# Optimization experiments

Hardware: AMD Instinct MI355X
Metric: run time of the kernel (lower is better)

Reference implementation:

```python
"""Hybrid decoder block: HGRN2 gated linear recurrence and multi-head latent attention as parallel
branches merged by per-channel sigmoid gates, then a SwiGLU FFN, both sub-layers sandwich-normalised.
Sixteen learned meta tokens are prepended before the first layer and dropped from the output.

Inputs:  x (BATCH, SEQ, D_MODEL) float32 plus learned parameters (see setup_inputs).
Output:  (BATCH, SEQ, D_MODEL).
"""
import jax, jax.numpy as jnp
from jax import lax

D_MODEL = 1024
BATCH = 32
SEQ = 2048
DEPTH = 1

N_META = 16
NORM_EPS = 1e-6
HG_HEADS = 8
HG_DK = D_MODEL // HG_HEADS
HG_DV = D_MODEL // HG_HEADS
HG_WIDTH = HG_HEADS * HG_DK
HG_CHUNK = 16
MLA_HEADS = 8
QK_NOPE = 128
QK_ROPE = 64
V_HEAD = 128
Q_LORA = 256
KV_LORA = 256
ROPE_THETA = 10000.0
ATTN_BLOCK = 128
FFN_HIDDEN = ((8 * D_MODEL + 3 * 256 - 1) // (3 * 256)) * 256
IN_SIZES = (HG_WIDTH, HG_WIDTH, HG_WIDTH, HG_WIDTH,
            Q_LORA, KV_LORA, QK_ROPE,
            D_MODEL, D_MODEL)
IN_COLS = sum(IN_SIZES)


def rms_norm(x, g):
    xf = x.astype(jnp.float32)
    y = xf * lax.rsqrt(jnp.mean(xf * xf, axis=-1, keepdims=True) + NORM_EPS)
    return (y * g.astype(jnp.float32)).astype(x.dtype)


def rope_tables(length):
    pos = jnp.arange(length, dtype=jnp.float32)
    inv_freq = 1.0 / (ROPE_THETA ** (jnp.arange(0, QK_ROPE, 2, dtype=jnp.float32) / QK_ROPE))
    ang = pos[:, None] * inv_freq[None, :]
    return jnp.cos(ang), jnp.sin(ang)


def apply_rope(t, cos, sin):
    t32 = t.astype(jnp.float32)
    t1, t2 = jnp.split(t32, 2, axis=-1)
    return jnp.concatenate([t1 * cos - t2 * sin, t2 * cos + t1 * sin], axis=-1).astype(t.dtype)


def hgrn2_chunk_scan(q, k, v, logf):
    """Chunkwise S_t = diag(f_t) S_{t-1} + k_t v_t^T, o_t = S_t^T q_t. All (B, L, H, d) float32."""
    B, L, H, _ = q.shape
    n = L // HG_CHUNK

    def to_chunks(t):
        return t.reshape(B, n, HG_CHUNK, H, t.shape[-1]).transpose(1, 0, 3, 2, 4)

    xs = (to_chunks(q), to_chunks(k), to_chunks(v), to_chunks(logf))
    causal = jnp.tril(jnp.ones((HG_CHUNK, HG_CHUNK), dtype=bool))[:, :, None]

    def step(S, inp):
        qb, kb, vb, gb = inp
        b = jnp.cumsum(gb, axis=2)
        o_inter = jnp.einsum('bhtk,bhkv->bhtv', qb * jnp.exp(b), S)
        diff = b[:, :, :, None, :] - b[:, :, None, :, :]
        decay = jnp.exp(jnp.where(causal, diff, -jnp.inf))
        A = jnp.einsum('bhtsk,bhsk->bhts', decay * qb[:, :, :, None, :], kb)
        o_intra = jnp.einsum('bhts,bhsv->bhtv', A, vb)
        b_last = b[:, :, -1:, :]
        S_new = jnp.exp(b_last[:, :, 0, :])[..., None] * S + jnp.einsum(
            'bhsk,bhsv->bhkv', kb * jnp.exp(b_last - b), vb)
        return S_new, o_inter + o_intra

    S0 = jnp.zeros((B, H, q.shape[-1], v.shape[-1]), jnp.float32)
    _, ys = lax.scan(step, S0, xs)
    return ys.transpose(1, 0, 3, 2, 4).reshape(B, L, H, v.shape[-1])


def hgrn2_mixer(q, f_pre, i, g, lb, norm_g):
    B, L, _ = q.shape
    split = lambda t: t.reshape(B, L, HG_HEADS, -1).astype(jnp.float32)
    qh = jax.nn.silu(split(q))
    lbh = lb.astype(jnp.float32).reshape(HG_HEADS, HG_DK)
    fgate = lbh + (1.0 - lbh) * jax.nn.sigmoid(split(f_pre))
    o = hgrn2_chunk_scan(qh, 1.0 - fgate, split(i), jnp.log(fgate))
    o = rms_norm(o, norm_g) * jax.nn.silu(split(g))
    return o.reshape(B, L, HG_WIDTH).astype(q.dtype)


def mla_mixer(c_q, c_kv, k_pe, q_norm_g, w_q_b, kv_norm_g, w_kv_b, cos, sin):
    B, L, _ = c_q.shape
    q = (rms_norm(c_q, q_norm_g) @ w_q_b).reshape(B, L, MLA_HEADS, QK_NOPE + QK_ROPE)
    q_nope = q[..., :QK_NOPE]
    q_pe = apply_rope(q[..., QK_NOPE:], cos[:, None, :], sin[:, None, :])
    kv = (rms_norm(c_kv, kv_norm_g) @ w_kv_b).reshape(B, L, MLA_HEADS, QK_NOPE + V_HEAD)
    k_nope, v = kv[..., :QK_NOPE], kv[..., QK_NOPE:]
    k_pe = apply_rope(k_pe, cos, sin)
    scale = (QK_NOPE + QK_ROPE) ** -0.5
    bounds = [(0, N_META)] + [(N_META + s, min(N_META + s + ATTN_BLOCK, L))
                              for s in range(0, L - N_META, ATTN_BLOCK)]
    outs = []
    for start, end in bounds:
        s = (jnp.einsum('bqhd,bkhd->bhqk', q_nope[:, start:end], k_nope[:, :end])
             + jnp.einsum('bqhr,bkr->bhqk', q_pe[:, start:end], k_pe[:, :end]))
        s = s.astype(jnp.float32) * scale
        qpos = jnp.arange(start, end)[:, None]
        kpos = jnp.arange(end)[None, :]
        s = jnp.where(kpos <= qpos, s, -jnp.inf)
        p = jax.nn.softmax(s, axis=-1).astype(v.dtype)
        outs.append(jnp.einsum('bhqk,bkhd->bqhd', p, v[:, :end]))
    o = jnp.concatenate(outs, axis=1)
    return o.reshape(B, L, MLA_HEADS * V_HEAD)


def setup_inputs(seed: int = 0) -> dict:
    key = jax.random.key(seed)
    ks = jax.random.split(key, 20)
    nrm = lambda k, shape, scale: jax.random.normal(k, shape, jnp.float32) * scale
    gain = lambda k, shape: 1.0 + 0.02 * jax.random.normal(k, shape, jnp.float32)
    return {
        "x": nrm(ks[0], (BATCH, SEQ, D_MODEL), 1.0),
        "meta_tokens": nrm(ks[1], (N_META, D_MODEL), 1.0),
        "w_in": nrm(ks[2], (DEPTH, D_MODEL, IN_COLS), D_MODEL ** -0.5),
        "b_gate": nrm(ks[3], (DEPTH, 2 * D_MODEL), 0.01),
        "lb_logits": nrm(ks[4], (DEPTH + 1, HG_WIDTH), 0.1),
        "hg_norm_g": gain(ks[5], (DEPTH, HG_DV)),
        "w_hg_o": nrm(ks[6], (DEPTH, HG_WIDTH, D_MODEL), HG_WIDTH ** -0.5),
        "q_a_norm_g": gain(ks[7], (DEPTH, Q_LORA)),
        "w_q_b": nrm(ks[8], (DEPTH, Q_LORA, MLA_HEADS * (QK_NOPE + QK_ROPE)), Q_LORA ** -0.5),
        "kv_a_norm_g": gain(ks[9], (DEPTH, KV_LORA)),
        "w_kv_b": nrm(ks[10], (DEPTH, KV_LORA, MLA_HEADS * (QK_NOPE + V_HEAD)), KV_LORA ** -0.5),
        "w_mla_o": nrm(ks[11], (DEPTH, MLA_HEADS * V_HEAD, D_MODEL), (MLA_HEADS * V_HEAD) ** -0.5),
        "w_out": nrm(ks[12], (DEPTH, D_MODEL, D_MODEL), D_MODEL ** -0.5),
        "mix_pre_g": gain(ks[13], (DEPTH, D_MODEL)),
        "mix_post_g": gain(ks[14], (DEPTH, D_MODEL)),
        "ffn_pre_g": gain(ks[15], (DEPTH, D_MODEL)),
        "ffn_post_g": gain(ks[16], (DEPTH, D_MODEL)),
        "w_ffn_in": nrm(ks[17], (DEPTH, D_MODEL, 2 * FFN_HIDDEN), D_MODEL ** -0.5),
        "w_ffn_out": nrm(ks[18], (DEPTH, FFN_HIDDEN, D_MODEL), FFN_HIDDEN ** -0.5),
    }


def reference(x, meta_tokens, w_in, b_gate, lb_logits, hg_norm_g, w_hg_o, q_a_norm_g, w_q_b,
              kv_a_norm_g, w_kv_b, w_mla_o, w_out, mix_pre_g, mix_post_g, ffn_pre_g, ffn_post_g,
              w_ffn_in, w_ffn_out):
    B = x.shape[0]
    meta = jnp.broadcast_to(meta_tokens[None].astype(x.dtype), (B, N_META, D_MODEL))
    h = jnp.concatenate([meta, x], axis=1)
    L = h.shape[1]
    cos, sin = rope_tables(L)
    lower_bounds = jnp.cumsum(jax.nn.softmax(lb_logits.astype(jnp.float32), axis=0), axis=0)
    splits = []
    acc = 0
    for sz in IN_SIZES[:-2]:
        acc += sz
        splits.append(acc)
    for l in range(DEPTH):
        u = rms_norm(h, mix_pre_g[l])
        proj = u @ w_in[l]
        hq, hf, hi, hg, cq, ckv, kpe, gates = jnp.split(proj, splits, axis=-1)
        y_a = hgrn2_mixer(hq, hf, hi, hg, lower_bounds[l], hg_norm_g[l]) @ w_hg_o[l]
        y_b = mla_mixer(cq, ckv, kpe, q_a_norm_g[l], w_q_b[l], kv_a_norm_g[l], w_kv_b[l],
                        cos, sin) @ w_mla_o[l]
        gate_a, gate_b = jnp.split(jax.nn.sigmoid(gates + b_gate[l]), 2, axis=-1)
        mixed = (gate_a * y_a + gate_b * y_b) @ w_out[l]
        h = h + rms_norm(mixed, mix_post_g[l])
        u = rms_norm(h, ffn_pre_g[l])
        gt, up = jnp.split(u @ w_ffn_in[l], 2, axis=-1)
        h = h + rms_norm((jax.nn.silu(gt) * up) @ w_ffn_out[l], ffn_post_g[l])
    return h[:, N_META:, :]
```

## Files before the change

### kernel.hip

```cpp
#include <hip/hip_runtime.h>
#include <hip/hip_cooperative_groups.h>
#include <cstdio>
#include <cstdint>
namespace cg = cooperative_groups;
#define LAS __attribute__((address_space(3)))
typedef unsigned short bf16;
typedef float f32x4 __attribute__((ext_vector_type(4)));
typedef float f32x16 __attribute__((ext_vector_type(16)));
typedef short bf16x8 __attribute__((ext_vector_type(8)));
typedef short s16x4 __attribute__((ext_vector_type(4)));
typedef unsigned u32x4 __attribute__((ext_vector_type(4)));
typedef unsigned u32x2 __attribute__((ext_vector_type(2)));
constexpr int DM = 1024, NBATCH = 32, SEQ = 2048, MR = NBATCH * SEQ, NMETA = 16, MP = MR + 256;
constexpr int FFH = 2816, N_IN = 6912, NWAVES = 8, NTHREADS = 512;
constexpr float EPS = 1e-6f;
constexpr size_t MiB = 1u << 20;
constexpr size_t WS_SSQ = 0;
constexpr size_t WS_ROPE = 2 * MiB;
constexpr size_t WS_W = 4 * MiB;
constexpr size_t W_IN = WS_W, W_FIN = W_IN + (size_t)N_IN * DM * 2, W_FOUT = W_FIN + (size_t)2 * FFH * DM * 2, W_HGO = W_FOUT + (size_t)DM * FFH * 2,
                 W_MLAO = W_HGO + 2 * MiB, W_OUT = W_MLAO + 2 * MiB, W_QB = W_OUT + 2 * MiB, W_KVB = W_QB + (size_t)1536 * 256 * 2, W_END = W_KVB + (size_t)2048 * 256 * 2;
static_assert(W_END <= 48 * MiB, "weights");
constexpr size_t RSZ = 129 * MiB;
constexpr size_t WS_R0 = 48 * MiB, WS_R1 = WS_R0 + RSZ, WS_R2 = WS_R1 + RSZ, WS_R3 = WS_R2 + RSZ, WS_R4 = WS_R3 + RSZ, WS_R5 = WS_R4 + RSZ;
constexpr size_t WS_CQ = WS_R5 + RSZ, WS_CKV = WS_CQ + 33 * MiB, WS_KPE = WS_CKV + 33 * MiB, WS_PART = WS_KPE + 9 * MiB, WS_END = WS_PART + 12 * MiB;
constexpr size_t PART_Q = WS_PART, PART_KV = WS_PART + 2 * MiB, PART_1 = WS_PART + 4 * MiB, PART_2 = WS_PART + 8 * MiB;
static_assert((size_t)MP * DM * 2 <= RSZ && (size_t)MP * 256 * 2 <= 33 * MiB && (size_t)MP * 64 * 2 <= 9 * MiB && (size_t)MR * FFH * 2 <= 3 * RSZ, "ws map");
constexpr int LDS_BYTES = 147456, XB_LDS_OFF = 147456 - 256;
constexpr size_t WS_BAR = WS_SSQ + 1536 * 1024, WS_BAR_BYTES = 16384;

namespace pg8 {
#define PG8_LAS __attribute__((address_space(3)))
typedef unsigned short bf16_t;
typedef short bf16x8 __attribute__((ext_vector_type(8)));
typedef float f32x4 __attribute__((ext_vector_type(4)));
typedef unsigned u32x4 __attribute__((ext_vector_type(4)));
constexpr int BM = 256, BK = 64, HALF = 128, HTB = HALF * BK * 2  , STAGE_BYTES = 8 * HTB, NXCD = 8, WGM = 8;

__host__ __device__ __forceinline__ int lds_byte(int r, int c) { const int st = (r >> 4) * 2 + (c >> 5), rr = r & 15, cc = c & 31, ob = rr * 64 + cc * 2; return st * 1024 + (ob ^ (((ob >> 9) & 1) << 5)); }
__host__ __device__ __forceinline__ void stage_rc(int b, int& R, int& C) { const int st = b / 1024, sb = b % 1024, swz = sb ^ (((sb >> 9) & 1) << 5); R = (st >> 1) * 16 + swz / 64; C = (st & 1) * 32 + (swz % 64) / 2; }
__host__ __device__ __forceinline__ int perm32(int rho) { const int n = rho >> 4, i = rho & 15; return 8 * (i >> 2) + 4 * n + (i & 3); }

struct Unit { int pm, pn, sel; };
struct Gemm { const bf16_t* A; const bf16_t* Bt; int M, N, K; const bf16_t* A2; const bf16_t* Bt2; };

struct StaticOrder {
    int nM, nN, nwg, G, c;
    __host__ __device__ void init(int M, int N, int G_, int c_) { nM = M / BM; nN = N / BM; nwg = nM * nN; G = G_; c = c_; }
    __host__ __device__ bool next(int i, Unit& u) const {
        const long L = (long)i * G + c; if (L >= nwg) return false;
        int wgid = (int)L; { const int q = nwg / NXCD, r = nwg % NXCD, xcd = wgid % NXCD, off = wgid / NXCD; wgid = (xcd < r ? xcd * (q + 1) : r * (q + 1) + (xcd - r) * q) + off; }
        const int nig = WGM * nN, gid = wgid / nig, fm = gid * WGM, gsz = (nM - fm) < WGM ? (nM - fm) : WGM;
        u.pm = fm + ((wgid % nig) % gsz); u.pn = (wgid % nig) / gsz; u.sel = 0; return true;
    }
    __device__ __forceinline__ void a_ready(const Unit&) const {}
    __device__ __forceinline__ void done(const Unit&) const {}
};

typedef float cvt_f32x2 __attribute__((ext_vector_type(2))); typedef __bf16 cvt_bf16x2 __attribute__((ext_vector_type(2)));
__device__ __forceinline__ unsigned cvt_pk_bf16(float lo, float hi) { const cvt_f32x2 v = {lo, hi}; const cvt_bf16x2 b = __builtin_convertvector(v, cvt_bf16x2); return __builtin_bit_cast(unsigned, b); }
__device__ __forceinline__ u32x4 pack8(const f32x4 a, const f32x4 b) { u32x4 w; w.x = cvt_pk_bf16(a[0], a[1]); w.y = cvt_pk_bf16(a[2], a[3]); w.z = cvt_pk_bf16(b[0], b[1]); w.w = cvt_pk_bf16(b[2], b[3]); return w; }
__device__ __forceinline__ void unpack8(const u32x4 w, f32x4& a, f32x4& b) {
    a[0] = __uint_as_float(w.x << 16); a[1] = __uint_as_float(w.x & 0xffff0000u); a[2] = __uint_as_float(w.y << 16); a[3] = __uint_as_float(w.y & 0xffff0000u);
    b[0] = __uint_as_float(w.z << 16); b[1] = __uint_as_float(w.z & 0xffff0000u); b[2] = __uint_as_float(w.w << 16); b[3] = __uint_as_float(w.w & 0xffff0000u); }
__device__ __forceinline__ float sigm(float x) { return __builtin_amdgcn_rcpf(1.0f + __builtin_amdgcn_exp2f(x * -1.4426950408889634f)); }
__device__ __forceinline__ float sigm_new(float x) { return __builtin_amdgcn_rcpf(1.0f + __builtin_amdgcn_exp2f(x * -1.4426950408889634f)); }
__device__ __forceinline__ f32x4 sigm4_new(const f32x4 v) { f32x4 o; o[0] = sigm_new(v[0]); o[1] = sigm_new(v[1]); o[2] = sigm_new(v[2]); o[3] = sigm_new(v[3]); return o; }
__device__ __forceinline__ f32x4 silu4_new(const f32x4 v) { return v * sigm4_new(v); }
__device__ __forceinline__ f32x4 sigm4(const f32x4 v) { f32x4 o; o[0] = sigm(v[0]); o[1] = sigm(v[1]); o[2] = sigm(v[2]); o[3] = sigm(v[3]); return o; }
__device__ __forceinline__ f32x4 silu4(const f32x4 v) { return v * sigm4(v); }
constexpr int EP_MR = 65536;
constexpr float EP_EPS = 1e-6f;
__device__ __forceinline__ int pos_of_row(int r) { return r < EP_MR ? 16 + (r & 2047) : ((r - EP_MR) < 16 ? (r - EP_MR) : 0); }
__device__ __forceinline__ void rope4(f32x4& a, f32x4& b, const float* cs4) {
    const f32x4 t0 = ((const f32x4*)cs4)[0], t1 = ((const f32x4*)cs4)[1];
    const f32x4 c = {t0[0], t0[2], t1[0], t1[2]}, s = {t0[1], t0[3], t1[1], t1[3]};
    const f32x4 na = a * c - b * s, nb = b * c + a * s; a = na; b = nb;
}
__device__ __forceinline__ void rope8(f32x4& a0, f32x4& a1, f32x4& b0, f32x4& b1, const float* cs, int pos, int i0) {
    const float* t = cs + ((size_t)pos * 32 + i0) * 2;
    rope4(a0, b0, t); asm volatile("" ::: "memory"); rope4(a1, b1, t + 8);
}
#define EPI_ROWLOOP _Pragma("unroll") for (int ai = 0; ai < 2; ++ai) _Pragma("unroll") for (int m = 0; m < 4; ++m)

struct EpiInProj {
    static constexpr bool PERM = true, AFTER_DRAIN = false;
    bf16_t *HQ, *HF, *HI, *HG, *CQ, *CKV, *GATES, *KPE; float* ssq_q; float* ssq_kv; const float* b_gate; const float* ropecs;
    __device__ __forceinline__ void operator()(const f32x4 (&acc)[2][2][4][2], const Unit& u, int wr, int wc, int fr, int fq) const {
        const int pn = u.pn, row0 = u.pm * BM + wr * 64 + fr, cl = wc * 32 + 8 * fq;
        if (pn < 16) {
            bf16_t* base = pn < 4 ? HQ : pn < 8 ? HF : pn < 12 ? HI : HG; const bool act = (pn < 4) || (pn >= 12);
            const int col0 = (pn & 3) * 256 + cl;
            EPI_ROWLOOP { bf16_t* rowp = base + (size_t)(row0 + ai * HALF + m * 16) * 1024 + col0;
#pragma unroll
                for (int bj = 0; bj < 2; ++bj) { f32x4 v0 = acc[ai][bj][m][0], v1 = acc[ai][bj][m][1]; if (act) { v0 = silu4(v0); v1 = silu4(v1); }
                    *(u32x4*)(rowp + bj * HALF) = pack8(v0, v1); } }
        } else if (pn < 18) {
            bf16_t* base = pn == 16 ? CQ : CKV; float* part = pn == 16 ? ssq_q : ssq_kv;
            EPI_ROWLOOP { const int r = row0 + ai * HALF + m * 16; bf16_t* rowp = base + (size_t)r * 256 + cl; float s = 0.f;
#pragma unroll
                for (int bj = 0; bj < 2; ++bj) { const f32x4 v0 = acc[ai][bj][m][0], v1 = acc[ai][bj][m][1];
                    s += (v0[0] * v0[0] + v0[1] * v0[1]) + (v0[2] * v0[2] + v0[3] * v0[3]) + (v1[0] * v1[0] + v1[1] * v1[1]) + (v1[2] * v1[2] + v1[3] * v1[3]);
                    *(u32x4*)(rowp + bj * HALF) = pack8(v0, v1); }
                s += __shfl_xor(s, 16); s += __shfl_xor(s, 32);
                if (fq == 0) part[(size_t)r * 4 + wc] = s; }
        } else if (pn < 26) {
            if (u.pm * BM >= EP_MR) return;
            const int gc = (pn - 18) * 256 + cl;
            f32x4 bv[2][2];
#pragma unroll
            for (int bj = 0; bj < 2; ++bj) { bv[bj][0] = *(const f32x4*)(b_gate + gc + bj * HALF); bv[bj][1] = *(const f32x4*)(b_gate + gc + bj * HALF + 4); }
// ... 288 lines not shown
                  for (int j = 0; j < 4; ++j) v[q][j] = *(const f32x4*)(src + 4 * lane + 256 * j); } }
#pragma unroll
          for (int q = 0; q < 2; ++q) { const int rq = r + q * NGW; if (rq >= MP) break;
              u32x2* o8 = (u32x2*)(U + (size_t)rq * DM) + lane; float s = 0.f;
#pragma unroll
              for (int j = 0; j < 4; ++j) s += (v[q][j][0] * v[q][j][0] + v[q][j][1] * v[q][j][1]) + (v[q][j][2] * v[q][j][2] + v[q][j][3] * v[q][j][3]);
              const float rstd = __builtin_amdgcn_rsqf(wave_sum(s) * (1.0f / DM) + EPS);
#pragma unroll
              for (int j = 0; j < 4; ++j) { const f32x4 w = v[q][j] * rstd * gg[j]; o8[64 * j] = (u32x2){cvtpk(w[0], w[1]), cvtpk(w[2], w[3])}; } } } }
}

__device__ __forceinline__ void scan_phase(const Params& p, LAS unsigned char* lds) {
    const bf16* HQ = (const bf16*)(p.ws + WS_R1); const bf16* HF = (const bf16*)(p.ws + WS_R2); bf16* HIO = (bf16*)(p.ws + WS_R3); const bf16* HG = (const bf16*)(p.ws + WS_R4);
    LAS float* fS = (LAS float*)lds; LAS float* kS = fS + 2048; LAS float* qS = kS + 2048; LAS float* vS = qS + 2048; LAS float* gS = vS + 2048; LAS float* oP = gS + 2048;
    int tid_ = threadIdx.x; asm volatile("" : "+v"(tid_));
    const int tid = tid_, v = tid & 127, kq = tid >> 7, ls = tid >> 5, lk = (tid & 31) * 4;
    for (int item = blockIdx.x; item < NBATCH * 8; item += gridDim.x) {
        const int b = item >> 3, h = item & 7;
        float lbv[4], gn[4];
#pragma unroll
        for (int e = 0; e < 4; ++e) { const float l0 = p.lb_logits[h * 128 + lk + e], l1 = p.lb_logits[1024 + h * 128 + lk + e]; lbv[e] = 1.0f / (1.0f + __expf(l1 - l0)); gn[e] = p.hg_norm_g[lk + e]; }
        float S[32];
#pragma unroll
        for (int j = 0; j < 32; ++j) S[j] = 0.f;
        u32x2 rq, rf, ri, rg;
        { const size_t off = (size_t)(MR + ls) * DM + h * 128 + lk; rq = *(const u32x2*)(HQ + off); rf = *(const u32x2*)(HF + off); ri = *(const u32x2*)(HIO + off); rg = *(const u32x2*)(HG + off); }
        for (int ch = 0; ch <= 128; ++ch) {
            const int row0 = ch == 0 ? MR : b * SEQ + (ch - 1) * 16;
            { const float fx[4] = {bf_lo(rf.x), bf_hi(rf.x), bf_lo(rf.y), bf_hi(rf.y)};
              f32x4 f4, k4;
#pragma unroll
              for (int e = 0; e < 4; ++e) { const float f = lbv[e] + (1.0f - lbv[e]) * sigmf(fx[e]); f4[e] = f; k4[e] = 1.0f - f; }
              *(LAS f32x4*)(fS + ls * 128 + lk) = f4; *(LAS f32x4*)(kS + ls * 128 + lk) = k4;
              *(LAS f32x4*)(qS + ls * 128 + lk) = (f32x4){bf_lo(rq.x), bf_hi(rq.x), bf_lo(rq.y), bf_hi(rq.y)};
              *(LAS f32x4*)(vS + ls * 128 + lk) = (f32x4){bf_lo(ri.x), bf_hi(ri.x), bf_lo(ri.y), bf_hi(ri.y)};
              *(LAS f32x4*)(gS + ls * 128 + lk) = (f32x4){bf_lo(rg.x), bf_hi(rg.x), bf_lo(rg.y), bf_hi(rg.y)}; }
            __syncthreads();
            if (ch < 128) { const size_t off = (size_t)(b * SEQ + ch * 16 + ls) * DM + h * 128 + lk; rq = *(const u32x2*)(HQ + off); rf = *(const u32x2*)(HF + off); ri = *(const u32x2*)(HIO + off); rg = *(const u32x2*)(HG + off); }
#pragma unroll 2
            for (int s = 0; s < 16; ++s) { const float vv = vS[s * 128 + v]; float oa = 0.f;
#pragma unroll
                for (int j4 = 0; j4 < 8; ++j4) { const f32x4 f4 = *(const LAS f32x4*)(fS + s * 128 + 32 * kq + 4 * j4), k4 = *(const LAS f32x4*)(kS + s * 128 + 32 * kq + 4 * j4), q4 = *(const LAS f32x4*)(qS + s * 128 + 32 * kq + 4 * j4);
#pragma unroll
                    for (int e = 0; e < 4; ++e) { S[4 * j4 + e] = f4[e] * S[4 * j4 + e] + k4[e] * vv; oa += q4[e] * S[4 * j4 + e]; } }
                oP[(kq * 16 + s) * 128 + v] = oa; __builtin_amdgcn_sched_barrier(0); }
            __syncthreads();
            if (ch > 0) {
                f32x4 o4 = *(const LAS f32x4*)(oP + (0 * 16 + ls) * 128 + lk);
                o4 += *(const LAS f32x4*)(oP + (1 * 16 + ls) * 128 + lk); o4 += *(const LAS f32x4*)(oP + (2 * 16 + ls) * 128 + lk); o4 += *(const LAS f32x4*)(oP + (3 * 16 + ls) * 128 + lk);
                float ss = (o4[0] * o4[0] + o4[1] * o4[1]) + (o4[2] * o4[2] + o4[3] * o4[3]);
#pragma unroll
                for (int o = 1; o < 32; o <<= 1) ss += __shfl_xor(ss, o);
                const float rstd = __builtin_amdgcn_rsqf(ss * (1.0f / 128.0f) + EPS);
                const f32x4 g4 = *(const LAS f32x4*)(gS + ls * 128 + lk);
                const float o0 = o4[0] * rstd * gn[0] * g4[0], o1 = o4[1] * rstd * gn[1] * g4[1], o2 = o4[2] * rstd * gn[2] * g4[2], o3 = o4[3] * rstd * gn[3] * g4[3];
                *(u32x2*)(HIO + (size_t)(row0 + ls) * DM + h * 128 + lk) = (u32x2){cvtpk(o0, o1), cvtpk(o2, o3)};
            }
            __syncthreads();
        }
    }
}

struct ScanRaw { u32x4 a, b; };
struct ScanSt { s16x4 vf; float gv[4]; };
constexpr int SC_QD = 0, SC_KI = 4352, SC_KST = 8704, SC_DEC = 12800, SC_SSQ = 13312, SC_BUF = 16384, SC_RS = 272, SC_RAW = 2 * SC_BUF, SC_RAWSZ = 16384;
__device__ __forceinline__ float bf2f(unsigned h) { return __uint_as_float(h << 16); }
__device__ __forceinline__ void scan_load(ScanRaw& r, const bf16* P0, const bf16* P1, size_t off) { r.a = *(const u32x4*)(P0 + off); r.b = *(const u32x4*)(P1 + off); }
__device__ __forceinline__ void scan_stage(const ScanRaw& r, LAS unsigned char* raw, int tid) {
    const int row = (tid >> 4) & 15, slot = ((tid & 15) + 2 * (row >> 2)) & 15; LAS unsigned char* d = raw + (tid >> 8) * 4096 + row * 256 + slot * 16;
    *(LAS u32x4*)(d) = r.a; *(LAS u32x4*)(d + 8192) = r.b;
}
__device__ __forceinline__ void scan_gate(const LAS unsigned char* raw, ScanSt& st, LAS unsigned char* buf, float lb, int w, int l16, int g) {
    const float L2E = 1.4426950408889634f;
    const LAS unsigned char* e = raw + (4 * g) * 256 + ((2 * w + (l16 >> 3) + 2 * g) & 15) * 16 + (l16 & 7) * 2;
    unsigned rq[4], rf[4], rv[4], rg[4];
#pragma unroll
    for (int j = 0; j < 4; ++j) { rq[j] = *(const LAS unsigned short*)(e + j * 256); rf[j] = *(const LAS unsigned short*)(e + 4096 + j * 256); rv[j] = *(const LAS unsigned short*)(e + 8192 + j * 256); rg[j] = *(const LAS unsigned short*)(e + 12288 + j * 256); }
    float qv[4], kk[4], cs[4]; float run = 0.f;
#pragma unroll
    for (int j = 0; j < 4; ++j) { const float x = bf2f(rf[j]); const float sg = __builtin_amdgcn_rcpf(1.0f + __builtin_amdgcn_exp2f(-x * L2E));
        const float f = lb + (1.0f - lb) * sg; kk[j] = (1.0f - lb) * (1.0f - sg); run += __builtin_amdgcn_logf(f); cs[j] = run; qv[j] = bf2f(rq[j]); }
    const float T = run, t1 = __shfl_xor(T, 16), t2 = __shfl_xor(T, 32), t3 = __shfl_xor(t1, 32);
    const float E = g == 0 ? 0.f : (g == 1 ? t1 : (g == 2 ? (t2 + t3) : (t1 + t2 + t3))), blast = (T + t1) + (t2 + t3);
    float qd[4], ki[4], ks[4];
#pragma unroll
    for (int j = 0; j < 4; ++j) { const float bj = E + cs[j]; qd[j] = qv[j] * __builtin_amdgcn_exp2f(bj); ki[j] = kk[j] * __builtin_amdgcn_exp2f(-bj); ks[j] = kk[j] * __builtin_amdgcn_exp2f(blast - bj); }
    const int colb = (16 * w + l16) * 2;
    const unsigned q01 = cvtpk(qd[0], qd[1]), q23 = cvtpk(qd[2], qd[3]), k01 = cvtpk(ki[0], ki[1]), k23 = cvtpk(ki[2], ki[3]);
    LAS unsigned char* qp = buf + SC_QD + (4 * g) * SC_RS + colb; LAS unsigned char* kp = buf + SC_KI + (4 * g) * SC_RS + colb;
    *(LAS unsigned short*)(qp) = (unsigned short)(q01 & 0xffffu); *(LAS unsigned short*)(qp + SC_RS) = (unsigned short)(q01 >> 16);
    *(LAS unsigned short*)(qp + 2 * SC_RS) = (unsigned short)(q23 & 0xffffu); *(LAS unsigned short*)(qp + 3 * SC_RS) = (unsigned short)(q23 >> 16);
    *(LAS unsigned short*)(kp) = (unsigned short)(k01 & 0xffffu); *(LAS unsigned short*)(kp + SC_RS) = (unsigned short)(k01 >> 16);
    *(LAS unsigned short*)(kp + 2 * SC_RS) = (unsigned short)(k23 & 0xffffu); *(LAS unsigned short*)(kp + 3 * SC_RS) = (unsigned short)(k23 >> 16);
    *(LAS u32x2*)(buf + SC_KST + (16 * w + l16) * 32 + 8 * g) = (u32x2){cvtpk(ks[0], ks[1]), cvtpk(ks[2], ks[3])};
    if (g == 0) *(LAS float*)(buf + SC_DEC + (16 * w + l16) * 4) = __builtin_amdgcn_exp2f(blast);
    st.vf = __builtin_bit_cast(s16x4, (u32x2){rv[0] | (rv[1] << 16), rv[2] | (rv[3] << 16)});
#pragma unroll
    for (int j = 0; j < 4; ++j) st.gv[j] = bf2f(rg[j]);
}
__device__ __forceinline__ bf16x8 cat44(const s16x4 a, const s16x4 b) { return (bf16x8){a[0], a[1], a[2], a[3], b[0], b[1], b[2], b[3]}; }
__device__ __forceinline__ void scan_mma(f32x4 (&St)[8], const ScanSt& st, f32x4& o, LAS unsigned char* buf, int w, int l16, int g) {
    const LAS unsigned char* qp = buf + SC_QD + l16 * SC_RS + 8 * g; const LAS unsigned char* kp = buf + SC_KI + l16 * SC_RS + 8 * g;
    bf16x8 qd[4], ki[4];
#pragma unroll
    for (int ks = 0; ks < 4; ++ks) { qd[ks] = cat44(*(const LAS s16x4*)(qp + 64 * ks), *(const LAS s16x4*)(qp + 64 * ks + 32)); ki[ks] = cat44(*(const LAS s16x4*)(kp + 64 * ks), *(const LAS s16x4*)(kp + 64 * ks + 32)); }
    f32x4 at = {0.f, 0.f, 0.f, 0.f};
#pragma unroll
    for (int ks = 0; ks < 4; ++ks) at = __builtin_amdgcn_mfma_f32_16x16x32_bf16(ki[ks], qd[ks], at, 0, 0, 0);
#pragma unroll
    for (int i = 0; i < 4; ++i) if (4 * g + i > l16) at[i] = 0.f;
    const s16x4 pf = __builtin_bit_cast(s16x4, (u32x2){cvtpk(at[0], at[1]), cvtpk(at[2], at[3])});
    f32x4 oo = {0.f, 0.f, 0.f, 0.f};
#pragma unroll
    for (int ks = 0; ks < 4; ++ks) { const f32x4 s0 = St[2 * ks], s1 = St[2 * ks + 1];
        const bf16x8 sb = __builtin_bit_cast(bf16x8, (u32x4){cvtpk(s0[0], s0[1]), cvtpk(s0[2], s0[3]), cvtpk(s1[0], s1[1]), cvtpk(s1[2], s1[3])});
        oo = __builtin_amdgcn_mfma_f32_16x16x32_bf16(qd[ks], sb, oo, 0, 0, 0); }
    oo = __builtin_amdgcn_mfma_f32_16x16x16bf16_1k(pf, st.vf, oo, 0, 0, 0);
#pragma unroll
    for (int kt = 0; kt < 8; ++kt) { const s16x4 kst = *(const LAS s16x4*)(buf + SC_KST + (16 * kt + l16) * 32 + 8 * g); const f32x4 d4 = *(const LAS f32x4*)(buf + SC_DEC + (16 * kt + 4 * g) * 4);
        St[kt] = __builtin_amdgcn_mfma_f32_16x16x16bf16_1k(kst, st.vf, St[kt] * d4, 0, 0, 0); }
    o = oo;
    f32x4 q2 = oo * oo;
#pragma unroll
    for (int off = 1; off < 16; off <<= 1) { q2[0] += __shfl_xor(q2[0], off); q2[1] += __shfl_xor(q2[1], off); q2[2] += __shfl_xor(q2[2], off); q2[3] += __shfl_xor(q2[3], off); }
    if (l16 == 0) *(LAS f32x4*)(buf + SC_SSQ + (w * 16 + 4 * g) * 4) = q2;
}
__device__ __forceinline__ void scan_finish(const f32x4& o, const ScanSt& st, const LAS unsigned char* buf, bf16* HIO, size_t off, float gn, int g) {
    f32x4 tot = {0.f, 0.f, 0.f, 0.f};
#pragma unroll
    for (int w8 = 0; w8 < 8; ++w8) tot += *(const LAS f32x4*)(buf + SC_SSQ + (w8 * 16 + 4 * g) * 4);
#pragma unroll
    for (int i = 0; i < 4; ++i) { const float val = o[i] * __builtin_amdgcn_rsqf(tot[i] * (1.0f / 128.0f) + EPS) * gn * st.gv[i]; HIO[off + (size_t)i * DM] = (unsigned short)(cvtpk(val, 0.f) & 0xffffu); }
}
__device__ __forceinline__ void scan_mfma_phase(const Params& p, LAS unsigned char* lds) {
    const bf16* HQ = (const bf16*)(p.ws + WS_R1); const bf16* HF = (const bf16*)(p.ws + WS_R2); bf16* HIO = (bf16*)(p.ws + WS_R3); const bf16* HG = (const bf16*)(p.ws + WS_R4);
    int tid_ = threadIdx.x; asm volatile("" : "+v"(tid_));
    const int lane = tid_ & 63, w = __builtin_amdgcn_readfirstlane(tid_ >> 6), l16 = lane & 15, g = lane >> 4;
    LAS unsigned char* buf0 = lds; LAS unsigned char* buf1 = lds + SC_BUF;
    for (int item = blockIdx.x; item < NBATCH * 8; item += gridDim.x) {
        const int b = item >> 3, h = item & 7, col = h * 128 + 16 * w + l16;
        const float lb = 1.0f / (1.0f + __expf(p.lb_logits[1024 + col] - p.lb_logits[col])), gn = p.hg_norm_g[16 * w + l16];
        f32x4 St[8];
#pragma unroll
        for (int kt = 0; kt < 8; ++kt) St[kt] = (f32x4){0.f, 0.f, 0.f, 0.f};
#define SC_OFF(c) (((c) == 0 ? (size_t)MR : (size_t)b * SEQ + (size_t)((c) - 1) * 16) + 4 * g) * DM + col
#define SC_BAR() asm volatile("s_waitcnt lgkmcnt(0)\n\ts_barrier" ::: "memory")
        const bf16* P0 = (tid_ >> 8) ? HF : HQ; const bf16* P1 = (tid_ >> 8) ? HG : (const bf16*)HIO;
#define SC_LOFF(c) ((((c) == 0 ? (size_t)MR : (size_t)b * SEQ + (size_t)((c) - 1) * 16) + ((tid_ >> 4) & 15)) * DM + h * 128 + (tid_ & 15) * 8)
#define SC_LOFFC(c) SC_LOFF(((c) < 128 ? (c) : 128))
#define SC_SLOT(c) (lds + SC_RAW + ((c) % 3) * SC_RAWSZ)
        ScanRaw rawA, rawB; ScanSt st0, st1; f32x4 oprev = {0.f, 0.f, 0.f, 0.f};
        scan_load(rawA, P0, P1, SC_LOFF(0)); scan_load(rawB, P0, P1, SC_LOFF(1));
        scan_stage(rawA, SC_SLOT(0), tid_); scan_stage(rawB, SC_SLOT(1), tid_);
        scan_load(rawB, P0, P1, SC_LOFF(2));
        SC_BAR();
        scan_gate(SC_SLOT(0), st0, buf0, lb, w, l16, g);
        SC_BAR();
        for (int i = 0; i < 130; i += 2) {
            scan_load(rawA, P0, P1, SC_LOFFC(i + 3));
            if (i >= 2) scan_finish(oprev, st1, buf1, HIO, SC_OFF(i - 1), gn, g);
            if (w < 4) { scan_gate(SC_SLOT(i + 1), st1, buf1, lb, w, l16, g); scan_mma(St, st0, oprev, buf0, w, l16, g); }
            else       { scan_mma(St, st0, oprev, buf0, w, l16, g); scan_gate(SC_SLOT(i + 1), st1, buf1, lb, w, l16, g); }
            scan_stage(rawB, SC_SLOT(i + 2), tid_);
            SC_BAR();
            scan_load(rawB, P0, P1, SC_LOFFC(i + 4));
            if (i >= 2) scan_finish(oprev, st0, buf0, HIO, SC_OFF(i), gn, g);
            if (w < 4) { scan_gate(SC_SLOT(i + 2), st0, buf0, lb, w, l16, g); scan_mma(St, st1, oprev, buf1, w, l16, g); }
            else       { scan_mma(St, st1, oprev, buf1, w, l16, g); scan_gate(SC_SLOT(i + 2), st0, buf0, lb, w, l16, g); }
            scan_stage(rawA, SC_SLOT(i + 3), tid_);
            SC_BAR();
        }
#undef SC_LOFF
#undef SC_LOFFC
#undef SC_SLOT
#undef SC_OFF
#undef SC_BAR
        __syncthreads();
    }
}

__device__ __forceinline__ int crow(int r, int hi) { return (r & 3) + 8 * (r >> 2) + 4 * hi; }
typedef short v4i16_t __attribute__((ext_vector_type(4)));
__device__ __forceinline__ s16x4 vtr(const LAS unsigned char* ptr) { return __builtin_bit_cast(s16x4, __builtin_amdgcn_ds_read_tr16_b64_v4i16((LAS v4i16_t*)ptr)); }
constexpr int KS_STRIDE = 400, VS_STRIDE = 320  , KBUF = 64 * KS_STRIDE, VBUF = 64 * VS_STRIDE, ABUF = KBUF + VBUF;
__device__ __forceinline__ void attn_phase(const Params& p, LAS unsigned char* lds) {
    const bf16* QN = (const bf16*)(p.ws + WS_R1); const bf16* QR = (const bf16*)(p.ws + WS_R2); const bf16* KN = (const bf16*)(p.ws + WS_R0); const bf16* VV = (const bf16*)(p.ws + WS_R5);
    const bf16* KPE = (const bf16*)(p.ws + WS_KPE); bf16* AO = (bf16*)(p.ws + WS_R4);
    int tid_ = threadIdx.x; asm volatile("" : "+v"(tid_));
    const int tid = tid_, lane = tid & 63, wid = tid >> 6, c = lane & 31, hi = lane >> 5;
    const float NEG = -__builtin_inff();
    const int srow = tid >> 3, ssub = tid & 7;
    const int G_ = gridDim.x, vcu = (G_ % 8 == 0) ? (int)(blockIdx.x & 7) * (G_ >> 3) + (int)(blockIdx.x >> 3) : (int)blockIdx.x;
    for (int it = vcu; it < NBATCH * 8 * 4; it += G_) {
        const int bh = it >> 2, pp = it & 3, b = bh >> 3, h = bh & 7;
        for (int half = 0; half < 2; ++half) {
            const int qblk = half ? 7 - pp : pp;
            const int tq = qblk * 256 + wid * 32 + c;
            const size_t rowq = (size_t)b * SEQ + tq;
            bf16x8 qf[12];
#pragma unroll
            for (int d = 0; d < 8; ++d) qf[d] = *(const bf16x8*)(QN + rowq * 1024 + h * 128 + d * 16 + hi * 8);
#pragma unroll
            for (int d = 0; d < 4; ++d) qf[8 + d] = *(const bf16x8*)(QR + rowq * 512 + h * 64 + d * 16 + hi * 8);
            float mrun = -1e30f, lrun = 0.f; f32x16 o[4];
#pragma unroll
            for (int d = 0; d < 4; ++d) o[d] = (f32x16){};
            const int ntiles = 4 * qblk + 5;
            u32x4 kreg[3], vreg[2];
#define LOAD_TILE(JT) do { const int jt_ = (JT); const unsigned base_ = jt_ == 0 ? (unsigned)MR : (unsigned)(b * SEQ + (jt_ - 1) * 64); const int nvalid_ = jt_ == 0 ? NMETA : 64; \
                kreg[0] = kreg[1] = kreg[2] = vreg[0] = vreg[1] = (u32x4){0u, 0u, 0u, 0u}; \
                if (srow < nvalid_) { const unsigned ko_ = (base_ + srow) * 2048u + h * 256 + ssub * 16, po_ = (base_ + srow) * 128u + ssub * 16;     \
                    kreg[0] = *(const u32x4*)((const char*)KN + ko_); kreg[1] = *(const u32x4*)((const char*)KN + ko_ + 128u); kreg[2] = *(const u32x4*)((const char*)KPE + po_); \
                    vreg[0] = *(const u32x4*)((const char*)VV + ko_); vreg[1] = *(const u32x4*)((const char*)VV + ko_ + 128u); } } while (0)
#define STORE_TILE(OFF) do { LAS unsigned char* Kd_ = lds + (OFF); LAS unsigned char* kd = Kd_ + srow * KS_STRIDE + ssub * 16; LAS unsigned char* vd = Kd_ + KBUF + srow * VS_STRIDE + ssub * 16; \
                *(LAS u32x4*)(kd) = kreg[0]; *(LAS u32x4*)(kd + 128) = kreg[1]; *(LAS u32x4*)(kd + 256) = kreg[2]; *(LAS u32x4*)(vd) = vreg[0]; *(LAS u32x4*)(vd + 128) = vreg[1]; } while (0)
            LOAD_TILE(0); STORE_TILE(0); LOAD_TILE(1);
            __syncthreads();
            int ring_cur = 0, ring_nxt = ABUF;
#pragma unroll 1
            for (int jt = 0; jt < ntiles; ++jt) {
                LAS unsigned char* Ks = lds + ring_cur; LAS unsigned char* Vs = Ks + KBUF;
                f32x16 p0 = (f32x16){}, p1 = (f32x16){};
                { const LAS unsigned char* kp = Ks + c * KS_STRIDE + hi * 16;
                  bf16x8 a0 = *(const LAS bf16x8*)(kp), a1 = *(const LAS bf16x8*)(kp + 32 * KS_STRIDE);
#pragma unroll
                  for (int d = 0; d < 12; ++d) { bf16x8 n0 = a0, n1 = a1;
                      if (d < 11) { n0 = *(const LAS bf16x8*)(kp + (d + 1) * 32); n1 = *(const LAS bf16x8*)(kp + 32 * KS_STRIDE + (d + 1) * 32); }
                      p0 = __builtin_amdgcn_mfma_f32_32x32x16_bf16(a0, qf[d], p0, 0, 0, 0); p1 = __builtin_amdgcn_mfma_f32_32x32x16_bf16(a1, qf[d], p1, 0, 0, 0);
                      a0 = n0; a1 = n1; } }
                const LAS unsigned char* vb = Vs + (4 * hi + ((lane & 15) >> 2)) * VS_STRIDE + (((lane >> 4) & 1) * 16 + 4 * (lane & 3)) * 2;
                s16x4 vlo[2][4], vhi[2][4];
#pragma unroll
                for (int s = 0; s < 4; ++s) { vlo[0][s] = vtr(vb + (16 * s) * VS_STRIDE); vhi[0][s] = vtr(vb + (16 * s + 8) * VS_STRIDE); }
                if (jt == 0) {
#pragma unroll
                    for (int r = 0; r < 16; ++r) { if (crow(r, hi) >= NMETA) p0[r] = NEG; p1[r] = NEG; }
                } else if (jt - 1 >= 4 * qblk) {
                    const int kb = 64 * (jt - 1);
#pragma unroll
                    for (int r = 0; r < 16; ++r) { const int key = kb + crow(r, hi); if (key > tq) p0[r] = NEG; if (key + 32 > tq) p1[r] = NEG; }
                }
                float rm = p0[0];
#pragma unroll
                for (int r = 1; r < 16; ++r) rm = fmaxf(rm, p0[r]);
#pragma unroll
                for (int r = 0; r < 16; ++r) rm = fmaxf(rm, p1[r]);
                rm = fmaxf(rm, __shfl_xor(rm, 32));
                const float mn = fmaxf(mrun, rm), alpha = __builtin_amdgcn_exp2f(mrun - mn); mrun = mn;
                float ps = 0.f;
#pragma unroll
                for (int r = 0; r < 16; ++r) { p0[r] = __builtin_amdgcn_exp2f(p0[r] - mn); p1[r] = __builtin_amdgcn_exp2f(p1[r] - mn); ps += p0[r] + p1[r]; }
                lrun = lrun * alpha + ps;
                if (__any(alpha != 1.0f)) {
#pragma unroll
                    for (int d = 0; d < 4; ++d) o[d] *= alpha; }
                bf16x8 pf[4];
#pragma unroll
                for (int s = 0; s < 2; ++s) {
                    u32x4 w0 = {cvtpk(p0[8 * s + 0], p0[8 * s + 1]), cvtpk(p0[8 * s + 2], p0[8 * s + 3]), cvtpk(p0[8 * s + 4], p0[8 * s + 5]), cvtpk(p0[8 * s + 6], p0[8 * s + 7])};
                    u32x4 w1 = {cvtpk(p1[8 * s + 0], p1[8 * s + 1]), cvtpk(p1[8 * s + 2], p1[8 * s + 3]), cvtpk(p1[8 * s + 4], p1[8 * s + 5]), cvtpk(p1[8 * s + 6], p1[8 * s + 7])};
                    pf[s] = __builtin_bit_cast(bf16x8, w0); pf[2 + s] = __builtin_bit_cast(bf16x8, w1); }
                __builtin_amdgcn_sched_barrier(0);
                if (jt + 1 < ntiles) { STORE_TILE(ring_nxt); if (jt + 2 < ntiles) LOAD_TILE(jt + 2); }
                __builtin_amdgcn_sched_barrier(0);
#pragma unroll
                for (int d = 0; d < 4; ++d) {
                    if (d < 3) {
#pragma unroll
                        for (int s = 0; s < 4; ++s) { vlo[(d + 1) & 1][s] = vtr(vb + (16 * s) * VS_STRIDE + (d + 1) * 64); vhi[(d + 1) & 1][s] = vtr(vb + (16 * s + 8) * VS_STRIDE + (d + 1) * 64); } }
#pragma unroll
                    for (int s = 0; s < 4; ++s) {
                        const s16x4 lo = vlo[d & 1][s], hh = vhi[d & 1][s];
                        const bf16x8 vf = {lo[0], lo[1], lo[2], lo[3], hh[0], hh[1], hh[2], hh[3]};
                        o[d] = __builtin_amdgcn_mfma_f32_32x32x16_bf16(vf, pf[s], o[d], 0, 0, 0); } }
                __syncthreads();
                ring_cur = ring_nxt; ring_nxt = (ring_nxt == 2 * ABUF) ? 0 : ring_nxt + ABUF;
            }
#undef STORE_TILE
            const float ltot = lrun + __shfl_xor(lrun, 32), inv = 1.0f / ltot;
            bf16* orow = AO + rowq * 1024 + h * 128;
#pragma unroll
            for (int d = 0; d < 4; ++d)
#pragma unroll
                for (int g = 0; g < 4; ++g)
                    *(u32x2*)(orow + d * 32 + 8 * g + 4 * hi) = (u32x2){cvtpk(o[d][4 * g] * inv, o[d][4 * g + 1] * inv), cvtpk(o[d][4 * g + 2] * inv, o[d][4 * g + 3] * inv)};
        }
    }
}

__device__ __forceinline__ void rows1_phase(const Params& p) {
    const bf16* Y = (const bf16*)(p.ws + WS_R0); const f32x4* part = (const f32x4*)(p.ws + PART_1); bf16* U2 = (bf16*)(p.ws + WS_R1);
    int tid_ = threadIdx.x; asm volatile("" : "+v"(tid_));
    const int lane = tid_ & 63, gw = blockIdx.x * NWAVES + (tid_ >> 6), NGW = gridDim.x * NWAVES;
    f32x4 gp[4], g2[4];
#pragma unroll
    for (int j = 0; j < 4; ++j) { gp[j] = *(const f32x4*)(p.mix_post_g + 4 * lane + 256 * j); g2[j] = *(const f32x4*)(p.ffn_pre_g + 4 * lane + 256 * j); }
    for (int r = gw; r < MR; r += 2 * NGW) {
        u32x2 y[2][4]; f32x4 xv[2][4], qp[2][4];
#pragma unroll
        for (int q = 0; q < 2; ++q) { const size_t rr = (size_t)(r + q * NGW < MR ? r + q * NGW : r);
#pragma unroll
            for (int j = 0; j < 4; ++j) { y[q][j] = *((const u32x2*)(Y + rr * DM) + lane + 64 * j); xv[q][j] = *(const f32x4*)(p.x + rr * DM + 4 * lane + 256 * j); qp[q][j] = part[rr * 4 + j]; } }
#pragma unroll
        for (int q = 0; q < 2; ++q) { const int rq = r + q * NGW; if (rq >= MR) break; const size_t rr = (size_t)rq;
            const f32x4 qs = (qp[q][0] + qp[q][1]) + (qp[q][2] + qp[q][3]);
            const float rs = __builtin_amdgcn_rsqf(((qs[0] + qs[1]) + (qs[2] + qs[3])) * (1.0f / DM) + EPS);
            f32x4 hv[4]; float s = 0.f;
#pragma unroll
            for (int j = 0; j < 4; ++j) { const f32x4 yv = {bf_lo(y[q][j].x), bf_hi(y[q][j].x), bf_lo(y[q][j].y), bf_hi(y[q][j].y)};
                hv[j] = xv[q][j] + yv * rs * gp[j]; *((u32x2*)(p.out + rr * DM) + lane + 64 * j) = (u32x2){cvtpk(hv[j][0], hv[j][1]), cvtpk(hv[j][2], hv[j][3])};
                s += (hv[j][0] * hv[j][0] + hv[j][1] * hv[j][1]) + (hv[j][2] * hv[j][2] + hv[j][3] * hv[j][3]); }
            const float rs2 = __builtin_amdgcn_rsqf(wave_sum(s) * (1.0f / DM) + EPS);
#pragma unroll
            for (int j = 0; j < 4; ++j) { const f32x4 w = hv[j] * rs2 * g2[j]; *((u32x2*)(U2 + rr * DM) + lane + 64 * j) = (u32x2){cvtpk(w[0], w[1]), cvtpk(w[2], w[3])}; } }
    }
}
__device__ __forceinline__ void rows2_phase(const Params& p) {
    const bf16* Y = (const bf16*)(p.ws + WS_R0); const f32x4* part = (const f32x4*)(p.ws + PART_2);
    int tid_ = threadIdx.x; asm volatile("" : "+v"(tid_));
    const int lane = tid_ & 63, gw = blockIdx.x * NWAVES + (tid_ >> 6), NGW = gridDim.x * NWAVES;
    f32x4 gp[4];
#pragma unroll
    for (int j = 0; j < 4; ++j) gp[j] = *(const f32x4*)(p.ffn_post_g + 4 * lane + 256 * j);
    for (int r = gw; r < MR; r += 2 * NGW) {
        u32x2 y[2][4], hb[2][4]; f32x4 qp[2][4];
#pragma unroll
        for (int q = 0; q < 2; ++q) { const size_t rr = (size_t)(r + q * NGW < MR ? r + q * NGW : r);
#pragma unroll
            for (int j = 0; j < 4; ++j) { y[q][j] = *((const u32x2*)(Y + rr * DM) + lane + 64 * j); hb[q][j] = *((const u32x2*)(p.out + rr * DM) + lane + 64 * j); qp[q][j] = part[rr * 4 + j]; } }
        asm volatile("s_waitcnt vmcnt(0)" ::: "memory");
#pragma unroll
        for (int q = 0; q < 2; ++q) { const int rq = r + q * NGW; if (rq >= MR) break; const size_t rr = (size_t)rq;
            const f32x4 qs = (qp[q][0] + qp[q][1]) + (qp[q][2] + qp[q][3]);
            const float rs = __builtin_amdgcn_rsqf(((qs[0] + qs[1]) + (qs[2] + qs[3])) * (1.0f / DM) + EPS);
#pragma unroll
            for (int j = 0; j < 4; ++j) { const f32x4 yv = {bf_lo(y[q][j].x), bf_hi(y[q][j].x), bf_lo(y[q][j].y), bf_hi(y[q][j].y)};
                const f32x4 h1 = {bf_lo(hb[q][j].x), bf_hi(hb[q][j].x), bf_lo(hb[q][j].y), bf_hi(hb[q][j].y)};
                *(f32x4*)(p.out + rr * DM + 4 * lane + 256 * j) = h1 + yv * rs * gp[j]; } }
    }
}

#define XB_TMO      128
#define XB_XCNT(j)  (256  + 64 * (j))
#define XB_XSUB(j)  (1280 + 64 * (j))
#define XB_XGEN(j)  (2304 + 64 * (j))
#define XB_TOP      3328
#define XB_TOPGEN   3392
#define XCD_BAR_WORDS 3456
#define XB_SPIN_CAP (1u << 18)

__device__ __forceinline__ unsigned xb_ld(unsigned* p)              { return __hip_atomic_load(p, __ATOMIC_RELAXED, __HIP_MEMORY_SCOPE_AGENT); }
__device__ __forceinline__ unsigned xb_add(unsigned* p, unsigned v) { return __hip_atomic_fetch_add(p, v, __ATOMIC_RELAXED, __HIP_MEMORY_SCOPE_AGENT); }
__device__ __forceinline__ unsigned xb_xcc_id() { return (unsigned)__builtin_amdgcn_s_getreg((3 << 11) | 20) & 0xFu; }
#define XB_SPIN(cond, bar) do { unsigned _sp = 0; while (cond) { __builtin_amdgcn_s_sleep(1); \
    if ((++_sp & 255u) == 0u) { if (xb_ld(&(bar)[XB_TMO])) break; if (_sp > XB_SPIN_CAP) { atomicAdd(&(bar)[XB_TMO], 1u); break; } } } } while (0)

struct XcdBarrier {
    unsigned* bar; unsigned x;
    volatile LAS unsigned* st;
};

// ... 127 lines not shown
```

Measured before the change: 3.784 ms.

## Switch MLA attention to double-buffered LDS ring and reuse decay exponent in scan

The attention loop moves from a three-slot LDS ring with a two-tile-ahead register prefetch to a two-slot ping-pong. Each tile is stored at the top of the iteration, followed by one barrier and a one-tile-ahead global prefetch, and the loop is no longer forced to stay rolled. This frees LDS (the XB offset moves down), uses size_t addressing, and cuts the barrier placement to one per tile, at the cost of less prefetch distance. Separately, the HGRN2 scan gate computes exp2(blast) once and derives ks as ki*dec, saving one exp2 per element.

After: 3.690 ms. -2.5%, faster.

```diff
diff --git a/kernel.hip b/kernel.hip
--- a/kernel.hip
+++ b/kernel.hip
@@ -26,7 +26,7 @@
 constexpr size_t WS_CQ = WS_R5 + RSZ, WS_CKV = WS_CQ + 33 * MiB, WS_KPE = WS_CKV + 33 * MiB, WS_PART = WS_KPE + 9 * MiB, WS_END = WS_PART + 12 * MiB;
 constexpr size_t PART_Q = WS_PART, PART_KV = WS_PART + 2 * MiB, PART_1 = WS_PART + 4 * MiB, PART_2 = WS_PART + 8 * MiB;
 static_assert((size_t)MP * DM * 2 <= RSZ && (size_t)MP * 256 * 2 <= 33 * MiB && (size_t)MP * 64 * 2 <= 9 * MiB && (size_t)MR * FFH * 2 <= 3 * RSZ, "ws map");
-constexpr int LDS_BYTES = 147456, XB_LDS_OFF = 147456 - 256;
+constexpr int LDS_BYTES = 147456, XB_LDS_OFF = 131072 + 1024;
 constexpr size_t WS_BAR = WS_SSQ + 1536 * 1024, WS_BAR_BYTES = 16384;
 
 namespace pg8 {
@@ -481,9 +481,9 @@
         const float f = lb + (1.0f - lb) * sg; kk[j] = (1.0f - lb) * (1.0f - sg); run += __builtin_amdgcn_logf(f); cs[j] = run; qv[j] = bf2f(rq[j]); }
     const float T = run, t1 = __shfl_xor(T, 16), t2 = __shfl_xor(T, 32), t3 = __shfl_xor(t1, 32);
     const float E = g == 0 ? 0.f : (g == 1 ? t1 : (g == 2 ? (t2 + t3) : (t1 + t2 + t3))), blast = (T + t1) + (t2 + t3);
-    float qd[4], ki[4], ks[4];
-#pragma unroll
-    for (int j = 0; j < 4; ++j) { const float bj = E + cs[j]; qd[j] = qv[j] * __builtin_amdgcn_exp2f(bj); ki[j] = kk[j] * __builtin_amdgcn_exp2f(-bj); ks[j] = kk[j] * __builtin_amdgcn_exp2f(blast - bj); }
+    float qd[4], ki[4], ks[4]; const float dec = __builtin_amdgcn_exp2f(blast);
+#pragma unroll
+    for (int j = 0; j < 4; ++j) { const float bj = E + cs[j]; qd[j] = qv[j] * __builtin_amdgcn_exp2f(bj); ki[j] = kk[j] * __builtin_amdgcn_exp2f(-bj); ks[j] = ki[j] * dec; }
     const int colb = (16 * w + l16) * 2;
     const unsigned q01 = cvtpk(qd[0], qd[1]), q23 = cvtpk(qd[2], qd[3]), k01 = cvtpk(ki[0], ki[1]), k23 = cvtpk(ki[2], ki[3]);
     LAS unsigned char* qp = buf + SC_QD + (4 * g) * SC_RS + colb; LAS unsigned char* kp = buf + SC_KI + (4 * g) * SC_RS + colb;
@@ -492,7 +492,7 @@
     *(LAS unsigned short*)(kp) = (unsigned short)(k01 & 0xffffu); *(LAS unsigned short*)(kp + SC_RS) = (unsigned short)(k01 >> 16);
     *(LAS unsigned short*)(kp + 2 * SC_RS) = (unsigned short)(k23 & 0xffffu); *(LAS unsigned short*)(kp + 3 * SC_RS) = (unsigned short)(k23 >> 16);
     *(LAS u32x2*)(buf + SC_KST + (16 * w + l16) * 32 + 8 * g) = (u32x2){cvtpk(ks[0], ks[1]), cvtpk(ks[2], ks[3])};
-    if (g == 0) *(LAS float*)(buf + SC_DEC + (16 * w + l16) * 4) = __builtin_amdgcn_exp2f(blast);
+    if (g == 0) *(LAS float*)(buf + SC_DEC + (16 * w + l16) * 4) = dec;
     st.vf = __builtin_bit_cast(s16x4, (u32x2){rv[0] | (rv[1] << 16), rv[2] | (rv[3] << 16)});
 #pragma unroll
     for (int j = 0; j < 4; ++j) st.gv[j] = bf2f(rg[j]);
@@ -606,19 +606,19 @@
             for (int d = 0; d < 4; ++d) o[d] = (f32x16){};
             const int ntiles = 4 * qblk + 5;
             u32x4 kreg[3], vreg[2];
-#define LOAD_TILE(JT) do { const int jt_ = (JT); const unsigned base_ = jt_ == 0 ? (unsigned)MR : (unsigned)(b * SEQ + (jt_ - 1) * 64); const int nvalid_ = jt_ == 0 ? NMETA : 64; \
+#define LOAD_TILE(JT) do { const int jt_ = (JT); const size_t base_ = jt_ == 0 ? (size_t)MR : (size_t)b * SEQ + (size_t)(jt_ - 1) * 64; const int nvalid_ = jt_ == 0 ? NMETA : 64; \
                 kreg[0] = kreg[1] = kreg[2] = vreg[0] = vreg[1] = (u32x4){0u, 0u, 0u, 0u}; \
-                if (srow < nvalid_) { const unsigned ko_ = (base_ + srow) * 2048u + h * 256 + ssub * 16, po_ = (base_ + srow) * 128u + ssub * 16;     \
-                    kreg[0] = *(const u32x4*)((const char*)KN + ko_); kreg[1] = *(const u32x4*)((const char*)KN + ko_ + 128u); kreg[2] = *(const u32x4*)((const char*)KPE + po_); \
-                    vreg[0] = *(const u32x4*)((const char*)VV + ko_); vreg[1] = *(const u32x4*)((const char*)VV + ko_ + 128u); } } while (0)
-#define STORE_TILE(OFF) do { LAS unsigned char* Kd_ = lds + (OFF); LAS unsigned char* kd = Kd_ + srow * KS_STRIDE + ssub * 16; LAS unsigned char* vd = Kd_ + KBUF + srow * VS_STRIDE + ssub * 16; \
-                *(LAS u32x4*)(kd) = kreg[0]; *(LAS u32x4*)(kd + 128) = kreg[1]; *(LAS u32x4*)(kd + 256) = kreg[2]; *(LAS u32x4*)(vd) = vreg[0]; *(LAS u32x4*)(vd + 128) = vreg[1]; } while (0)
-            LOAD_TILE(0); STORE_TILE(0); LOAD_TILE(1);
-            __syncthreads();
-            int ring_cur = 0, ring_nxt = ABUF;
-#pragma unroll 1
+                if (srow < nvalid_) { const size_t r_ = base_ + srow; const size_t o_ = r_ * 1024 + h * 128 + ssub * 8; \
+                    kreg[0] = *(const u32x4*)(KN + o_); kreg[1] = *(const u32x4*)(KN + o_ + 64); kreg[2] = *(const u32x4*)(KPE + r_ * 64 + ssub * 8); \
+                    vreg[0] = *(const u32x4*)(VV + o_); vreg[1] = *(const u32x4*)(VV + o_ + 64); } } while (0)
+            LOAD_TILE(0);
             for (int jt = 0; jt < ntiles; ++jt) {
-                LAS unsigned char* Ks = lds + ring_cur; LAS unsigned char* Vs = Ks + KBUF;
+                LAS unsigned char* Ks = lds + (jt & 1) * ABUF; LAS unsigned char* Vs = Ks + KBUF;
+                { LAS unsigned char* kd = Ks + srow * KS_STRIDE + ssub * 16; LAS unsigned char* vd = Vs + srow * VS_STRIDE + ssub * 16;
+                  *(LAS u32x4*)(kd) = kreg[0]; *(LAS u32x4*)(kd + 128) = kreg[1]; *(LAS u32x4*)(kd + 256) = kreg[2]; *(LAS u32x4*)(vd) = vreg[0]; *(LAS u32x4*)(vd + 128) = vreg[1]; }
+                __syncthreads();
+                if (jt + 1 < ntiles) LOAD_TILE(jt + 1);
+                __builtin_amdgcn_sched_barrier(0);
                 f32x16 p0 = (f32x16){}, p1 = (f32x16){};
                 { const LAS unsigned char* kp = Ks + c * KS_STRIDE + hi * 16;
                   bf16x8 a0 = *(const LAS bf16x8*)(kp), a1 = *(const LAS bf16x8*)(kp + 32 * KS_STRIDE);
@@ -659,9 +659,6 @@
                     u32x4 w0 = {cvtpk(p0[8 * s + 0], p0[8 * s + 1]), cvtpk(p0[8 * s + 2], p0[8 * s + 3]), cvtpk(p0[8 * s + 4], p0[8 * s + 5]), cvtpk(p0[8 * s + 6], p0[8 * s + 7])};
                     u32x4 w1 = {cvtpk(p1[8 * s + 0], p1[8 * s + 1]), cvtpk(p1[8 * s + 2], p1[8 * s + 3]), cvtpk(p1[8 * s + 4], p1[8 * s + 5]), cvtpk(p1[8 * s + 6], p1[8 * s + 7])};
                     pf[s] = __builtin_bit_cast(bf16x8, w0); pf[2 + s] = __builtin_bit_cast(bf16x8, w1); }
-                __builtin_amdgcn_sched_barrier(0);
-                if (jt + 1 < ntiles) { STORE_TILE(ring_nxt); if (jt + 2 < ntiles) LOAD_TILE(jt + 2); }
-                __builtin_amdgcn_sched_barrier(0);
 #pragma unroll
                 for (int d = 0; d < 4; ++d) {
                     if (d < 3) {
@@ -672,10 +669,8 @@
                         const s16x4 lo = vlo[d & 1][s], hh = vhi[d & 1][s];
                         const bf16x8 vf = {lo[0], lo[1], lo[2], lo[3], hh[0], hh[1], hh[2], hh[3]};
                         o[d] = __builtin_amdgcn_mfma_f32_32x32x16_bf16(vf, pf[s], o[d], 0, 0, 0); } }
-                __syncthreads();
-                ring_cur = ring_nxt; ring_nxt = (ring_nxt == 2 * ABUF) ? 0 : ring_nxt + ABUF;
             }
-#undef STORE_TILE
+            __syncthreads();
             const float ltot = lrun + __shfl_xor(lrun, 32), inv = 1.0f / ltot;
             bf16* orow = AO + rowq * 1024 + h * 128;
 #pragma unroll
```
